# Kernel tuning notes

Measured on AMD Instinct MI355X. Metric: run time of the kernel, lower is better.

## Reference

```python
import jax, jax.numpy as jnp
from jax import lax
import numpy as np

D_MODEL = 1024
BATCH = 2
SEQ = 8192
DEPTH = 2
DEC_BATCH = 8
DEC_SEQ = 4096

GRID_W = 64
NA_HEAD_DIM = 32
NA_HEADS = D_MODEL // NA_HEAD_DIM
NA_ROWS = 8
NA_COLS = 16
NA_Q_COLS = 16
NA_K_COLS = NA_Q_COLS + NA_COLS
RWKV_HEAD_DIM = 64
RWKV_HEADS = D_MODEL // RWKV_HEAD_DIM
DECAY_LORA = 64
ICLR_LORA = 64
GATE_LORA = 160
GN_EPS = 64e-5
D_FF = 2816
N_EXPERTS = 8
TOP_K = 2
D_EXPERT = 3584
LN_EPS = 1e-5
N_EVEN = (DEPTH + 1) // 2
N_ODD = DEPTH // 2
ALPHA = (2 * DEPTH) ** 0.25
BETA = (8 * DEPTH) ** -0.25


def layer_norm(x, g, b):
    xf = x.astype(jnp.float32)
    xc = xf - jnp.mean(xf, axis=-1, keepdims=True)
    var = jnp.mean(xc * xc, axis=-1, keepdims=True)
    return (xc * lax.rsqrt(var + LN_EPS) * g.astype(jnp.float32) + b.astype(jnp.float32)).astype(x.dtype)


def _na_column_layout():
    n_cb = GRID_W // NA_Q_COLS
    q_cols = np.arange(GRID_W).reshape(n_cb, NA_Q_COLS)
    q_start = np.clip(q_cols - NA_COLS // 2, 0, GRID_W - NA_COLS)
    blk_start = np.clip(np.arange(n_cb) * NA_Q_COLS - NA_COLS // 2, 0, GRID_W - NA_K_COLS)
    key_cols = blk_start[:, None] + np.arange(NA_K_COLS)
    kc = key_cols[:, None, :]
    valid = (kc >= q_start[..., None]) & (kc < q_start[..., None] + NA_COLS)
    dc_idx = np.clip(kc - q_cols[..., None] + NA_COLS - 1, 0, 2 * NA_COLS - 2)
    return key_cols, valid, dc_idx


def neighbourhood_attention(x, w_qkv, rpb, w_o):
    b, l, d = x.shape
    rows = l // GRID_W
    kr = min(NA_ROWS, rows)
    n_cb = GRID_W // NA_Q_COLS
    key_cols, valid, dc_idx = _na_column_layout()
    qkv = jnp.einsum('bld,de->ble', x, w_qkv).reshape(b, rows, GRID_W, 3, NA_HEADS, NA_HEAD_DIM)
    q = qkv[:, :, :, 0] * (NA_HEAD_DIM ** -0.5)
    k = qkv[:, :, :, 1]
    v = qkv[:, :, :, 2]
    mask = np.broadcast_to(valid[:, :, None, :], (n_cb, NA_Q_COLS, kr, NA_K_COLS)).reshape(n_cb, NA_Q_COLS, kr * NA_K_COLS)

    def row_block(r):
        rs = jnp.clip(r - kr // 2, 0, rows - kr)
        q_r = lax.dynamic_index_in_dim(q, r, axis=1, keepdims=False).reshape(b, n_cb, NA_Q_COLS, NA_HEADS, NA_HEAD_DIM)

        def gather(t):
            t_r = lax.dynamic_slice_in_dim(t, rs, kr, axis=1)[:, :, key_cols]
            return jnp.moveaxis(t_r, 2, 1).reshape(b, n_cb, kr * NA_K_COLS, NA_HEADS, NA_HEAD_DIM)

        k_blk = gather(k)
        v_blk = gather(v)
        dr_idx = rs + jnp.arange(kr) - r + NA_ROWS - 1
        bias = rpb[:, dr_idx][:, :, dc_idx]
        bias = jnp.transpose(bias, (0, 2, 3, 1, 4)).reshape(NA_HEADS, n_cb, NA_Q_COLS, kr * NA_K_COLS)
        s = jnp.einsum('bcqhd,bckhd->bhcqk', q_r, k_blk).astype(jnp.float32) + bias.astype(jnp.float32)
        s = jnp.where(mask, s, -jnp.inf)
        p = jax.nn.softmax(s, axis=-1).astype(v.dtype)
        o = jnp.einsum('bhcqk,bckhd->bcqhd', p, v_blk)
        return o.reshape(b, GRID_W, d)

    out = lax.map(row_block, jnp.arange(rows))
    out = jnp.moveaxis(out, 0, 1).reshape(b, l, d)
    return jnp.einsum('bld,de->ble', out, w_o)


def _delta_rule_scan(r, w, k, v, a, bb, reverse):
    def step(S, inp):
        r_t, w_t, k_t, v_t, a_t, b_t = inp
        sa = jnp.einsum('bhvk,bhk->bhv', S, a_t)
        S = S * w_t[:, :, None, :] + sa[..., None] * b_t[:, :, None, :] + v_t[..., None] * k_t[:, :, None, :]
        return S, jnp.einsum('bhvk,bhk->bhv', S, r_t)
    s0 = jnp.zeros(r.shape[1:3] + (RWKV_HEAD_DIM, RWKV_HEAD_DIM), jnp.float32)
    _, y = lax.scan(step, s0, (r, w, k, v, a, bb), reverse=reverse)
    return jnp.moveaxis(y, 0, 1)


def rwkv7_bidirectional(x, mu, w_rkv, w0, w1, w2, a0, a1, a2, g1, g2, k_k, k_a, r_k, lnx_g, lnx_b, w_o):
    b, l, d = x.shape
    f32 = jnp.float32
    xp = jnp.pad(x, ((0, 0), (1, 1), (0, 0)))
    xx = 0.5 * (xp[:, :-2] + xp[:, 2:]) - x
    mix = lambda i: x + xx * mu[i]
    r, k, v = jnp.einsum('nbld,nde->nble', jnp.stack([mix(0), mix(2), mix(3)]), w_rkv)
    wl = w0[:, None, None, :] + jnp.einsum('zblr,zrd->zbld', jnp.tanh(jnp.einsum('bld,zdr->zblr', mix(1), w1)), w2)
    decay = jnp.exp(-jnp.exp(-jax.nn.softplus(-wl.astype(f32)) - 0.5))
    a = jax.nn.sigmoid((a0[:, None, None, :] + jnp.einsum('zblr,zrd->zbld', jnp.einsum('bld,zdr->zblr', mix(4), a1), a2)).astype(f32))
    g = jnp.einsum('blr,rd->bld', jax.nn.sigmoid(jnp.einsum('bld,dr->blr', mix(5), g1)), g2)
    heads = lambda t: t.reshape(t.shape[:-1] + (RWKV_HEADS, RWKV_HEAD_DIM))
    rf, kf, vf = heads(r.astype(f32)), heads(k.astype(f32)), heads(v.astype(f32))
    kk = heads(k.astype(f32) * k_k.astype(f32))
    kk = kk / jnp.maximum(jnp.sqrt(jnp.sum(kk * kk, axis=-1, keepdims=True)), 1e-12)
    a_h = heads(a)
    k_dir = kf[None] * (1.0 + (a_h - 1.0) * heads(k_a.astype(f32)))
    bb = kk[None] * a_h
    decay = heads(decay)
    tm = lambda t: jnp.moveaxis(t, 1, 0)
    r_t, v_t, na_t = tm(rf), tm(vf), tm(-kk)
    y_f = _delta_rule_scan(r_t, tm(decay[0]), tm(k_dir[0]), v_t, na_t, tm(bb[0]), reverse=False)
    y_b = _delta_rule_scan(r_t, tm(decay[1]), tm(k_dir[1]), v_t, na_t, tm(bb[1]), reverse=True)
    y = y_f + y_b
    yc = y - jnp.mean(y, axis=-1, keepdims=True)
    yn = (yc * lax.rsqrt(jnp.mean(yc * yc, axis=-1, keepdims=True) + GN_EPS)).reshape(b, l, d)
    yn = yn * lnx_g.astype(f32) + lnx_b.astype(f32)
    bonus = (jnp.sum(rf * (k_dir[0] + k_dir[1]) * r_k.astype(f32), axis=-1, keepdims=True) * vf).reshape(b, l, d)
    out = ((yn + bonus) * g.astype(f32)).astype(x.dtype)
    return jnp.einsum('bld,de->ble', out, w_o)


def swiglu(x, w_gate, w_up, w_down):
    h = jax.nn.silu(jnp.einsum('bld,df->blf', x, w_gate)) * jnp.einsum('bld,df->blf', x, w_up)
    return jnp.einsum('blf,fd->bld', h, w_down)


def moe_swiglu(x, w_router, b_router, w_gate, w_up, w_down):
    logits = jnp.einsum('bld,de->ble', x, w_router).astype(jnp.float32) + b_router.astype(jnp.float32)
    top_v, top_i = lax.top_k(logits, TOP_K)
    gates = jax.nn.softmax(top_v, axis=-1)
    combine = jnp.sum(jax.nn.one_hot(top_i, N_EXPERTS, dtype=jnp.float32) * gates[..., None], axis=-2).astype(x.dtype)
    out = jnp.zeros_like(x)
    for e in range(N_EXPERTS):
        out = out + combine[..., e:e + 1] * swiglu(x, w_gate[e], w_up[e], w_down[e])
    return out


def encoder_trunk(x, na_w_qkv, na_rpb, na_w_o, ffn_w_gate, ffn_w_up, ffn_w_down,
                  rwkv_mu, rwkv_w_rkv, rwkv_w0, rwkv_w1, rwkv_w2, rwkv_a0, rwkv_a1, rwkv_a2,
                  rwkv_g1, rwkv_g2, rwkv_k_k, rwkv_k_a, rwkv_r_k, rwkv_lnx_g, rwkv_lnx_b, rwkv_w_o,
                  moe_w_router, moe_b_router, moe_w_gate, moe_w_up, moe_w_down,
                  ln_mix_g, ln_mix_b, ln_ffn_g, ln_ffn_b):
    for i in range(DEPTH):
        j = i // 2
        if i % 2 == 0:
            h = neighbourhood_attention(x, na_w_qkv[j], na_rpb[j], na_w_o[j])
        else:
            h = rwkv7_bidirectional(x, rwkv_mu[j], rwkv_w_rkv[j], rwkv_w0[j], rwkv_w1[j], rwkv_w2[j],
                                    rwkv_a0[j], rwkv_a1[j], rwkv_a2[j], rwkv_g1[j], rwkv_g2[j],
                                    rwkv_k_k[j], rwkv_k_a[j], rwkv_r_k[j], rwkv_lnx_g[j], rwkv_lnx_b[j], rwkv_w_o[j])
        x = layer_norm(ALPHA * x + h, ln_mix_g[i], ln_mix_b[i])
        if i % 2 == 0:
            f = swiglu(x, ffn_w_gate[j], ffn_w_up[j], ffn_w_down[j])
        else:
            f = moe_swiglu(x, moe_w_router[j], moe_b_router[j], moe_w_gate[j], moe_w_up[j], moe_w_down[j])
        x = layer_norm(ALPHA * x + f, ln_ffn_g[i], ln_ffn_b[i])
    return x


def setup_inputs(seed: int = 0) -> dict:
    key = jax.random.key(seed)
    ks = iter(jax.random.split(key, 64))
    nrm = lambda shape, scale: jax.random.normal(next(ks), shape, jnp.float32) * scale
    D = D_MODEL
    s = D ** -0.5
    inp = {}
    inp['x_prompt'] = nrm((BATCH, SEQ, D), 1.0)
    inp['x_sample'] = nrm((DEC_BATCH, DEC_SEQ, D), 1.0)
    inp['na_w_qkv'] = jnp.concatenate([nrm((N_EVEN, D, D), s), nrm((N_EVEN, D, D), s), nrm((N_EVEN, D, D), s * BETA)], axis=-1)
    inp['na_rpb'] = nrm((N_EVEN, NA_HEADS, 2 * NA_ROWS - 1, 2 * NA_COLS - 1), 0.02)
    inp['na_w_o'] = nrm((N_EVEN, D, D), s * BETA)
    inp['ffn_w_gate'] = nrm((N_EVEN, D, D_FF), s * BETA)
    inp['ffn_w_up'] = nrm((N_EVEN, D, D_FF), s * BETA)
    inp['ffn_w_down'] = nrm((N_EVEN, D_FF, D), D_FF ** -0.5 * BETA)
    inp['rwkv_mu'] = jax.random.uniform(next(ks), (N_ODD, 6, D), jnp.float32)
    inp['rwkv_w_rkv'] = jnp.stack([nrm((N_ODD, D, D), s), nrm((N_ODD, D, D), s), nrm((N_ODD, D, D), s * BETA)], axis=1)
    inp['rwkv_w0'] = jnp.linspace(-6.0, -1.0, D, dtype=jnp.float32) + 0.5 + nrm((N_ODD, 2, D), 0.1)
    inp['rwkv_w1'] = nrm((N_ODD, 2, D, DECAY_LORA), s)
    inp['rwkv_w2'] = nrm((N_ODD, 2, DECAY_LORA, D), 0.1 * DECAY_LORA ** -0.5)
    inp['rwkv_a0'] = nrm((N_ODD, 2, D), 0.1)
    inp['rwkv_a1'] = nrm((N_ODD, 2, D, ICLR_LORA), s)
    inp['rwkv_a2'] = nrm((N_ODD, 2, ICLR_LORA, D), 0.1 * ICLR_LORA ** -0.5)
    inp['rwkv_g1'] = nrm((N_ODD, D, GATE_LORA), s)
    inp['rwkv_g2'] = nrm((N_ODD, GATE_LORA, D), GATE_LORA ** -0.5)
    inp['rwkv_k_k'] = 0.85 + nrm((N_ODD, D), 0.02)
    inp['rwkv_k_a'] = 1.0 + nrm((N_ODD, D), 0.02)
    inp['rwkv_r_k'] = nrm((N_ODD, RWKV_HEADS, RWKV_HEAD_DIM), 0.1)
    inp['rwkv_lnx_g'] = 1.0 + nrm((N_ODD, D), 0.02)
    inp['rwkv_lnx_b'] = nrm((N_ODD, D), 0.02)
    inp['rwkv_w_o'] = nrm((N_ODD, D, D), s * BETA)
    inp['moe_w_router'] = nrm((N_ODD, D, N_EXPERTS), s)
    inp['moe_b_router'] = nrm((N_ODD, N_EXPERTS), 0.01)
    inp['moe_w_gate'] = nrm((N_ODD, N_EXPERTS, D, D_EXPERT), s * BETA)
    inp['moe_w_up'] = nrm((N_ODD, N_EXPERTS, D, D_EXPERT), s * BETA)
    inp['moe_w_down'] = nrm((N_ODD, N_EXPERTS, D_EXPERT, D), D_EXPERT ** -0.5 * BETA)
    inp['ln_mix_g'] = 1.0 + nrm((DEPTH, D), 0.02)
    inp['ln_mix_b'] = nrm((DEPTH, D), 0.02)
    inp['ln_ffn_g'] = 1.0 + nrm((DEPTH, D), 0.02)
    inp['ln_ffn_b'] = nrm((DEPTH, D), 0.02)
    return inp
# ... rest of the reference not shown
```

## Files before the change

kernel.hip:

```cpp
#include <hip/hip_runtime.h>
#include <hip/hip_cooperative_groups.h>
#include <cstdio>
namespace cg = cooperative_groups;

#define LAS __attribute__((address_space(3)))
typedef unsigned short bf16_t;
typedef short bf16x8 __attribute__((ext_vector_type(8)));
typedef float f32x4 __attribute__((ext_vector_type(4)));
typedef float f32x16 __attribute__((ext_vector_type(16)));
typedef unsigned u32x4 __attribute__((ext_vector_type(4)));
typedef unsigned u32x2 __attribute__((ext_vector_type(2)));

constexpr int T = 49152, D = 1024;
constexpr float ALPHA = 1.41421356237309515f;
constexpr size_t SZ = (size_t)T * 1024 * 2;
constexpr size_t OFF_WRT = 0;
constexpr size_t OFF_W2T = OFF_WRT + 14680064;
constexpr size_t OFF_G2T = OFF_W2T + 524288;
constexpr size_t OFF_RWOT = OFF_G2T + 524288;
constexpr size_t OFF_CNT = OFF_RWOT + 2097152;
constexpr size_t OFF_TOKE = OFF_CNT + 256;
constexpr size_t OFF_TOKG = OFF_TOKE + 393216;
constexpr size_t OFF_TOKP = OFF_TOKG + 393216;
constexpr size_t OFF_ROWL = OFF_TOKP + 393216;
// ... 416 lines not shown
    int seq_row0, rows; if (R < 256) { seq_row0 = R & ~127; rows = 128; } else { seq_row0 = 256 + ((R - 256) & ~63); rows = 64; }
    const int r = R - seq_row0; int rs = r - 4; rs = rs < 0 ? 0 : rs; rs = rs > rows - 8 ? rows - 8 : rs;
    const int blk = (c == 0) ? 0 : (c == 1) ? 8 : (c == 2) ? 24 : 32;
    const int qcol = 16 * c + qi;
    const bf16x8 qf = *(const bf16x8*)(QK + (size_t)(R * 64 + qcol) * 2048 + h * 32 + g * 8);
    f32x4 s[8][2];
    const bf16_t* kbase = QK + ((size_t)(seq_row0 + rs) * 64 + blk + krho) * 2048 + 1024 + h * 32 + g * 8;
#pragma unroll
    for (int i = 0; i < 8; ++i)
#pragma unroll
      for (int hh = 0; hh < 2; ++hh) {
        const bf16x8 kf = *(const bf16x8*)(kbase + (size_t)(i * 64 + hh * 4) * 2048);
        s[i][hh] = __builtin_amdgcn_mfma_f32_16x16x32_bf16(kf, qf, (f32x4){0.f, 0.f, 0.f, 0.f}, 0, 0, 0);
      }
    if (rs - r == -4) {
#pragma unroll
      for (int i = 0; i < 8; ++i) { s[i][0] = s[i][0] + bias[i][0]; s[i][1] = s[i][1] + bias[i][1]; }
    } else {
      const float* ebr = eb + (rs - r + 7) * 512;
#pragma unroll
      for (int i = 0; i < 8; ++i) { s[i][0] = s[i][0] + *(const f32x4*)(ebr + i * 512); s[i][1] = s[i][1] + *(const f32x4*)(ebr + i * 512 + 4); }
    }
    float mx = -3.0e38f;
#pragma unroll
    for (int i = 0; i < 8; ++i)
#pragma unroll
      for (int hh = 0; hh < 2; ++hh) mx = fmaxf(fmaxf(mx, fmaxf(s[i][hh][0], s[i][hh][1])), fmaxf(s[i][hh][2], s[i][hh][3]));
    mx = fmaxf(mx, __shfl_xor(mx, 16)); mx = fmaxf(mx, __shfl_xor(mx, 32));
    float sum = 0.f;
#pragma unroll
    for (int i = 0; i < 8; ++i)
#pragma unroll
      for (int hh = 0; hh < 2; ++hh)
#pragma unroll
        for (int j = 0; j < 4; ++j) { const float e = __expf(s[i][hh][j] - mx); s[i][hh][j] = e; sum += e; }
    sum += __shfl_xor(sum, 16); sum += __shfl_xor(sum, 32);
    f32x4 o0 = {0.f, 0.f, 0.f, 0.f}, o1 = {0.f, 0.f, 0.f, 0.f};
#pragma unroll
    for (int i = 0; i < 8; ++i) {
      const u32x4 pu = pack8(s[i][0], s[i][1]); const bf16x8 pf = __builtin_bit_cast(bf16x8, pu);
      const bf16_t* vb = VT + (size_t)(seq_row0 + rs + i) * 65536 + (size_t)(h * 32 + qi) * 64 + blk + g * 8;
      const bf16x8 v0 = *(const bf16x8*)vb, v1 = *(const bf16x8*)(vb + 16 * 64);
      o0 = __builtin_amdgcn_mfma_f32_16x16x32_bf16(v0, pf, o0, 0, 0, 0);
      o1 = __builtin_amdgcn_mfma_f32_16x16x32_bf16(v1, pf, o1, 0, 0, 0);
    }
    const float inv = 1.f / sum;
    bf16_t* op = O + (size_t)(R * 64 + qcol) * 1024 + h * 32 + g * 4;
    u32x2 a, b; a[0] = cvt_pk_bf16(o0[0] * inv, o0[1] * inv); a[1] = cvt_pk_bf16(o0[2] * inv, o0[3] * inv); b[0] = cvt_pk_bf16(o1[0] * inv, o1[1] * inv); b[1] = cvt_pk_bf16(o1[2] * inv, o1[3] * inv);
    *(u32x2*)op = a; *(u32x2*)(op + 16) = b;
  }
}

constexpr int SC_WD = 0, SC_AA = 2048, SC_KD = 4096, SC_BB = 6144, SC_NA = 8192, SC_RR = 10240, SC_VV = 12288, SC_YO = 14336;
__device__ __forceinline__ void scan_chain(unsigned char* ws, LAS float* L, int chain) {
  const int tid = tid_(), wid = tid >> 6, lane = tid & 63;
  int h, z, Lq; size_t tok0;
  if (chain < 64) { h = (chain & 31) >> 1; z = chain & 1; Lq = 8192; tok0 = (size_t)(chain >> 5) * 8192; }
  else { const int c2 = chain - 64; h = (c2 & 31) >> 1; z = c2 & 1; Lq = 4096; tok0 = 16384 + (size_t)(c2 >> 5) * 4096; }
  const bf16_t* RKV = (const bf16_t*)(ws + OFF_RKV); const bf16_t* LBWA = (const bf16_t*)(ws + OFF_LBWA); const bf16_t* W2T = (const bf16_t*)(ws + OFF_W2T);
  bf16_t* Y = (bf16_t*)(ws + (z ? OFF_YB : OFF_YF)); float* bonus = (float*)(ws + OFF_BONUS);
  const int tk = tid >> 4, c4 = (tid & 15) * 4;
  const int vrow = wid * 8 + (lane >> 3), ko = lane & 7;
  const int mat = wid >> 1, ntile = wid & 1;
  const int ch0 = h * 64 + c4;
  const f32x4 kk4 = *(const f32x4*)(INP(18) + ch0), ka4 = *(const f32x4*)(INP(19) + ch0), rk4 = *(const f32x4*)(INP(20) + ch0);
  bf16x8 bfrag[4]; float bias0 = 0.f;
  if (wid < 4) { const int chb = h * 64 + ntile * 32 + (lane & 31);
#pragma unroll
    for (int ks = 0; ks < 4; ++ks) bfrag[ks] = *(const bf16x8*)(W2T + ((size_t)(mat * 2 + z) * 1024 + chb) * 64 + ks * 16 + (lane >> 5) * 8);
    bias0 = (mat ? INP(13) : INP(10))[z * 1024 + chb]; }
  const int nchunk = Lq / 32;
  u32x2 rawr, rawk, rawv; bf16x8 afrag[4];
  { const size_t tb = tok0 + (size_t)(z ? nchunk - 1 : 0) * 32; const bf16_t* rp = RKV + (tb + tk) * 3072 + ch0;
    rawr = *(const u32x2*)rp; rawk = *(const u32x2*)(rp + 1024); rawv = *(const u32x2*)(rp + 2048);
    if (wid < 4) {
#pragma unroll
      for (int ks = 0; ks < 4; ++ks) afrag[ks] = *(const bf16x8*)(LBWA + (tb + (lane & 31)) * 256 + mat * 128 + z * 64 + ks * 16 + (lane >> 5) * 8); } }
  float S[8];
#pragma unroll
  for (int j = 0; j < 8; ++j) S[j] = 0.f;
  for (int ci = 0; ci < nchunk; ++ci) {
    const size_t tb = tok0 + (size_t)(z ? nchunk - 1 - ci : ci) * 32;
    if (wid < 4) {
      f32x16 acc;
#pragma unroll
      for (int j = 0; j < 16; ++j) acc[j] = 0.f;
#pragma unroll
      for (int ks = 0; ks < 4; ++ks) acc = __builtin_amdgcn_mfma_f32_32x32x16_bf16(afrag[ks], bfrag[ks], acc, 0, 0, 0);
      LAS float* dst = L + (mat ? SC_AA : SC_WD) + ntile * 32 + (lane & 31);
#pragma unroll
      for (int rg = 0; rg < 16; ++rg) { const int row = (rg & 3) + 8 * (rg >> 2) + 4 * (lane >> 5); const float sg = sigmoidf_(acc[rg] + bias0);
        dst[row * 64] = mat ? sg : __expf(-0.60653065971263342f * sg); }
    }
    __syncthreads();
    {
      const float r4[4] = {bflo(rawr[0]), bfhi(rawr[0]), bflo(rawr[1]), bfhi(rawr[1])};
      const float k4[4] = {bflo(rawk[0]), bfhi(rawk[0]), bflo(rawk[1]), bfhi(rawk[1])};
      f32x4 kx; float ss = 0.f;
#pragma unroll
      for (int j = 0; j < 4; ++j) { kx[j] = k4[j] * kk4[j]; ss += kx[j] * kx[j]; }
      ss = red16(ss); const float inv = __builtin_amdgcn_rsqf(fmaxf(ss, 1e-24f));
      const f32x4 a4 = *(const LAS f32x4*)(L + SC_AA + tk * 64 + c4);
      f32x4 kd, bb, na, rr, vv; float bon = 0.f;
#pragma unroll
      for (int j = 0; j < 4; ++j) { const float kn = kx[j] * inv; kd[j] = k4[j] * (1.f + (a4[j] - 1.f) * ka4[j]); bb[j] = kn * a4[j]; na[j] = -kn; rr[j] = r4[j]; bon += r4[j] * kd[j] * rk4[j]; }
      vv[0] = bflo(rawv[0]); vv[1] = bfhi(rawv[0]); vv[2] = bflo(rawv[1]); vv[3] = bfhi(rawv[1]);
      *(LAS f32x4*)(L + SC_KD + tk * 64 + c4) = kd; *(LAS f32x4*)(L + SC_BB + tk * 64 + c4) = bb; *(LAS f32x4*)(L + SC_NA + tk * 64 + c4) = na;
      *(LAS f32x4*)(L + SC_RR + tk * 64 + c4) = rr; *(LAS f32x4*)(L + SC_VV + tk * 64 + c4) = vv;
      bon = red16(bon); if ((tid & 15) == 0) bonus[((tb + tk) * 16 + h) * 2 + z] = bon;
    }
    __syncthreads();
    if (ci + 1 < nchunk) { const size_t tn = tok0 + (size_t)(z ? nchunk - 2 - ci : ci + 1) * 32; const bf16_t* rp = RKV + (tn + tk) * 3072 + ch0;
      rawr = *(const u32x2*)rp; rawk = *(const u32x2*)(rp + 1024); rawv = *(const u32x2*)(rp + 2048);
      if (wid < 4) {
#pragma unroll
        for (int ks = 0; ks < 4; ++ks) afrag[ks] = *(const bf16x8*)(LBWA + (tn + (lane & 31)) * 256 + mat * 128 + z * 64 + ks * 16 + (lane >> 5) * 8); } }
    {
      typedef float f32x2 __attribute__((ext_vector_type(2)));
      const LAS float* base0 = L + ko * 8; const int sstep = z ? -64 : 64; const LAS float* bp = base0 + (z ? 31 * 64 : 0);
      const LAS float* vp = L + SC_VV + vrow + (z ? 31 * 64 : 0); LAS float* yp = L + SC_YO + vrow + (z ? 31 * 64 : 0);
      f32x4 cna0 = *(const LAS f32x4*)(bp + SC_NA), cna1 = *(const LAS f32x4*)(bp + SC_NA + 4), cw0 = *(const LAS f32x4*)(bp + SC_WD), cw1 = *(const LAS f32x4*)(bp + SC_WD + 4);
      f32x4 cb0 = *(const LAS f32x4*)(bp + SC_BB), cb1 = *(const LAS f32x4*)(bp + SC_BB + 4), cd0 = *(const LAS f32x4*)(bp + SC_KD), cd1 = *(const LAS f32x4*)(bp + SC_KD + 4);
      f32x4 cr0 = *(const LAS f32x4*)(bp + SC_RR), cr1 = *(const LAS f32x4*)(bp + SC_RR + 4); float cvv = *vp;
      f32x2 S0 = {S[0], S[1]}, S1 = {S[2], S[3]}, S2 = {S[4], S[5]}, S3 = {S[6], S[7]};
#define LO2(v) __builtin_shufflevector(v, v, 0, 1)
#define HI2(v) __builtin_shufflevector(v, v, 2, 3)
#pragma unroll 4
      for (int si = 0; si < 32; ++si) {
        f32x4 nna0, nna1, nw0, nw1, nb0, nb1, nd0, nd1, nr0, nr1; float nvv;
        const LAS float* bn = bp + ((si < 31) ? sstep : 0); const LAS float* vn = vp + ((si < 31) ? sstep : 0);
        nna0 = *(const LAS f32x4*)(bn + SC_NA); nna1 = *(const LAS f32x4*)(bn + SC_NA + 4); nw0 = *(const LAS f32x4*)(bn + SC_WD); nw1 = *(const LAS f32x4*)(bn + SC_WD + 4);
        nb0 = *(const LAS f32x4*)(bn + SC_BB); nb1 = *(const LAS f32x4*)(bn + SC_BB + 4); nd0 = *(const LAS f32x4*)(bn + SC_KD); nd1 = *(const LAS f32x4*)(bn + SC_KD + 4);
        nr0 = *(const LAS f32x4*)(bn + SC_RR); nr1 = *(const LAS f32x4*)(bn + SC_RR + 4); nvv = *vn;
        f32x2 p1 = S0 * LO2(cna0), p2 = S1 * HI2(cna0); p1 = S2 * LO2(cna1) + p1; p2 = S3 * HI2(cna1) + p2; p1 = p1 + p2;
        float sa = red8(p1[0] + p1[1]);
        const f32x2 sa2 = {sa, sa}, vv2 = {cvv, cvv};
        S0 = S0 * LO2(cw0) + (sa2 * LO2(cb0) + vv2 * LO2(cd0)); S1 = S1 * HI2(cw0) + (sa2 * HI2(cb0) + vv2 * HI2(cd0));
        S2 = S2 * LO2(cw1) + (sa2 * LO2(cb1) + vv2 * LO2(cd1)); S3 = S3 * HI2(cw1) + (sa2 * HI2(cb1) + vv2 * HI2(cd1));
        f32x2 q1 = S0 * LO2(cr0), q2 = S1 * HI2(cr0); q1 = S2 * LO2(cr1) + q1; q2 = S3 * HI2(cr1) + q2; q1 = q1 + q2;
        const float y = red8(q1[0] + q1[1]);
        if (ko == 0) *yp = y;
        cna0 = nna0; cna1 = nna1; cw0 = nw0; cw1 = nw1; cb0 = nb0; cb1 = nb1; cd0 = nd0; cd1 = nd1; cr0 = nr0; cr1 = nr1; cvv = nvv;
        bp = bn; vp = vn; yp += sstep;
      }
#undef LO2
#undef HI2
      S[0] = S0[0]; S[1] = S0[1]; S[2] = S1[0]; S[3] = S1[1]; S[4] = S2[0]; S[5] = S2[1]; S[6] = S3[0]; S[7] = S3[1];
    }
    __syncthreads();
    { const f32x4 yv = *(const LAS f32x4*)(L + SC_YO + tk * 64 + c4); u32x2 o; o[0] = cvt_pk_bf16(yv[0], yv[1]); o[1] = cvt_pk_bf16(yv[2], yv[3]);
      *(u32x2*)(Y + (tb + tk) * 1024 + ch0) = o; }
  }
  __syncthreads();
}

__global__ void __launch_bounds__(512, 2) mega(Params p) {
  cg::grid_group grid = cg::this_grid();
  LAS unsigned char* lds = (LAS unsigned char*)shm;
  LAS int* TS = (LAS int*)(lds + LDS_TS);
  unsigned char* ws = p.ws;
  { const unsigned* ka = (const unsigned*)__builtin_amdgcn_kernarg_segment_ptr(); if (threadIdx.x < 66) ((LAS unsigned*)(lds + LDS_TAB))[threadIdx.x] = ka[threadIdx.x]; }
  __syncthreads();
  const int G = gridDim.x, nw = G * 8;
  const long ngt = (long)G * 512;
#define PH_VARS const int tid = tid_(), lane = tid & 63, wid = tid >> 6, gw = blockIdx.x * 8 + wid; const long gt = (long)blockIdx.x * 512 + tid; (void)lane; (void)gw; (void)gt;
  float* X = p.X;

  { PH_VARS
  {
    int rot = 0; float* tile = (float*)shm;
    const float* wqkv = INP(2);
    rot = cvt_run(mkjob(wqkv, 3072, 1024, 1024, (bf16_t*)(ws + OFF_WQKT), 1024, 0, 0, nullptr, 0.17677669529663687f, 0), tile, rot);
    rot = cvt_run(mkjob(wqkv + 1024, 3072, 1024, 1024, (bf16_t*)(ws + OFF_WQKT), 1024, 1024, 0, nullptr, 1.f, 0), tile, rot);
    rot = cvt_run(mkjob(wqkv + 2048, 3072, 1024, 1024, (bf16_t*)(ws + OFF_WVT), 1024, 0, 0, nullptr, 1.f, 0), tile, rot);
    rot = cvt_run(mkjob(INP(4), 1024, 1024, 1024, (bf16_t*)(ws + OFF_WOT), 1024, 0, 0, nullptr, 1.f, 0), tile, rot);
    rot = cvt_run(mkjob(INP(5), 2816, 1024, 2816, (bf16_t*)(ws + OFF_WGUT), 1024, 0, 0, nullptr, 1.f, 1), tile, rot);
    rot = cvt_run(mkjob(INP(6), 2816, 1024, 2816, (bf16_t*)(ws + OFF_WGUT), 1024, 128, 0, nullptr, 1.f, 1), tile, rot);
    rot = cvt_run(mkjob(INP(7), 1024, 2816, 1024, (bf16_t*)(ws + OFF_WDT), 2816, 0, 0, nullptr, 1.f, 0), tile, rot);
    bf16_t* wrt = (bf16_t*)(ws + OFF_WRT); const float* mu = INP(8);
    for (int half = 0; half < 2; ++half) {
      const int c0 = half * 1024;
      rot = cvt_run(mkjob(INP(9), 1024, 1024, 1024, wrt, 2048, 0, c0, half ? mu + 0 * 1024 : nullptr, 1.f, 0), tile, rot);
      rot = cvt_run(mkjob(INP(9) + 1048576, 1024, 1024, 1024, wrt, 2048, 1024, c0, half ? mu + 2 * 1024 : nullptr, 1.f, 0), tile, rot);
      rot = cvt_run(mkjob(INP(9) + 2097152, 1024, 1024, 1024, wrt, 2048, 2048, c0, half ? mu + 3 * 1024 : nullptr, 1.f, 0), tile, rot);
      rot = cvt_run(mkjob(INP(11), 64, 1024, 64, wrt, 2048, 3072, c0, half ? mu + 1 * 1024 : nullptr, 1.f, 0), tile, rot);
      rot = cvt_run(mkjob(INP(11) + 65536, 64, 1024, 64, wrt, 2048, 3136, c0, half ? mu + 1 * 1024 : nullptr, 1.f, 0), tile, rot);
      rot = cvt_run(mkjob(INP(14), 64, 1024, 64, wrt, 2048, 3200, c0, half ? mu + 4 * 1024 : nullptr, 1.f, 0), tile, rot);
      rot = cvt_run(mkjob(INP(14) + 65536, 64, 1024, 64, wrt, 2048, 3264, c0, half ? mu + 4 * 1024 : nullptr, 1.f, 0), tile, rot);
      rot = cvt_run(mkjob(INP(16), 160, 1024, 160, wrt, 2048, 3328, c0, half ? mu + 5 * 1024 : nullptr, 1.f, 0), tile, rot);
    }
    rot = cvt_run(mkjob(nullptr, 0, 2048, 96, wrt, 2048, 3488, 0, nullptr, 1.f, 0), tile, rot);
    bf16_t* w2t = (bf16_t*)(ws + OFF_W2T);
    rot = cvt_run(mkjob(INP(12), 1024, 64, 1024, w2t, 64, 0, 0, nullptr, 1.f, 0), tile, rot);
    rot = cvt_run(mkjob(INP(12) + 65536, 1024, 64, 1024, w2t, 64, 1024, 0, nullptr, 1.f, 0), tile, rot);
    rot = cvt_run(mkjob(INP(15), 1024, 64, 1024, w2t, 64, 2048, 0, nullptr, 1.f, 0), tile, rot);
    rot = cvt_run(mkjob(INP(15) + 65536, 1024, 64, 1024, w2t, 64, 3072, 0, nullptr, 1.f, 0), tile, rot);
    rot = cvt_run(mkjob(INP(17), 1024, 160, 1024, (bf16_t*)(ws + OFF_G2T), 256, 0, 0, nullptr, 1.f, 0), tile, rot);
    rot = cvt_run(mkjob(nullptr, 0, 96, 1024, (bf16_t*)(ws + OFF_G2T), 256, 0, 160, nullptr, 1.f, 0), tile, rot);
    rot = cvt_run(mkjob(INP(23), 1024, 1024, 1024, (bf16_t*)(ws + OFF_RWOT), 1024, 0, 0, nullptr, 1.f, 0), tile, rot);
    bf16_t* xb = (bf16_t*)(ws + OFF_XB);
    { const float* x0 = INP(0); const float* x1 = INP(1);
    for (long i0 = gt; i0 < (long)T * 256; i0 += 4 * ngt) { f32x4 v[4];
#pragma unroll
      for (int u = 0; u < 4; ++u) { const long i = i0 + u * ngt; if (i < (long)T * 256) v[u] = (i < 16384L * 256) ? *(const f32x4*)(x0 + i * 4) : *(const f32x4*)(x1 + (i - 16384L * 256) * 4); }
// ... 19 lines not shown
  { Gemm g{(const bf16_t*)(ws + OFF_XB), (const bf16_t*)(ws + OFF_WQKT), 1024}; StaticOrder S; S.init(T, 2048); EpiStore E{(bf16_t*)(ws + OFF_QK), 2048}; gemm_phase(lds, g, S, E); }
  { Gemm g{(const bf16_t*)(ws + OFF_WVT), (const bf16_t*)(ws + OFF_XB), 1024}; StaticOrder S; S.init(1024, T); EpiVT E{(bf16_t*)(ws + OFF_VT)}; gemm_phase(lds, g, S, E); }
  }
  xcd_barrier(xb);
  { PH_VARS
  attn_phase((const bf16_t*)(ws + OFF_QK), (const bf16_t*)(ws + OFF_VT), (const float*)(ws + OFF_EB), (bf16_t*)(ws + OFF_O));
  }
  xcd_barrier(xb);
  { PH_VARS
  { Gemm g{(const bf16_t*)(ws + OFF_O), (const bf16_t*)(ws + OFF_WOT), 1024}; StaticOrder S; S.init(T, 1024); EpiResid E{X}; gemm_phase(lds, g, S, E); }
  }
  xcd_barrier(xb);
  { PH_VARS
  { bf16_t* xb = (bf16_t*)(ws + OFF_XB);
    for (int row = gw; row < T; row += 2 * nw) { const int rw1 = (row + nw < T) ? row + nw : row; f32x4 oo[2][4]; ln_row2(X + (size_t)row * 1024, X + (size_t)rw1 * 1024, INP(29), INP(30), lane, oo[0], oo[1]);
#pragma unroll
      for (int h = 0; h < 2; ++h) { const int rr = h ? rw1 : row;
#pragma unroll
        for (int k = 0; k < 4; ++k) { *(f32x4*)(X + (size_t)rr * 1024 + k * 256 + lane * 4) = oo[h][k]; u32x2 q; q[0] = cvt_pk_bf16(oo[h][k][0], oo[h][k][1]); q[1] = cvt_pk_bf16(oo[h][k][2], oo[h][k][3]); *(u32x2*)(xb + (size_t)rr * 1024 + k * 256 + lane * 4) = q; } } } }
  }
  xcd_barrier(xb);
  { PH_VARS
  { Gemm g{(const bf16_t*)(ws + OFF_XB), (const bf16_t*)(ws + OFF_WGUT), 1024}; StaticOrder S; S.init(T, 5632); EpiSwiglu E{(bf16_t*)(ws + OFF_H), 2816, 1 << 20, 0}; gemm_phase(lds, g, S, E); }
  }
  xcd_barrier(xb);
  { Gemm g{(const bf16_t*)(ws + OFF_H), (const bf16_t*)(ws + OFF_WDT), 2816}; StaticOrder S; S.init(T, 1024); EpiResid E{X}; gemm_phase(lds, g, S, E); }
  xcd_barrier(xb);
  { PH_VARS
  for (int row = gw; row < T; row += 2 * nw) { const int rw1 = (row + nw < T) ? row + nw : row; f32x4 oo[2][4]; ln_row2(X + (size_t)row * 1024, X + (size_t)rw1 * 1024, INP(31), INP(32), lane, oo[0], oo[1]);
#pragma unroll
    for (int h = 0; h < 2; ++h)
#pragma unroll
      for (int k = 0; k < 4; ++k) *(f32x4*)(X + (size_t)(h ? rw1 : row) * 1024 + k * 256 + lane * 4) = oo[h][k]; }
  }
  xcd_barrier(xb);
  { PH_VARS
  { bf16_t* xb2 = (bf16_t*)(ws + OFF_XB2);
    for (int row = gw; row < T; row += nw) {
      const int s0 = row < 16384 ? (row & ~8191) : 16384 + ((row - 16384) & ~4095), len = row < 16384 ? 8192 : 4096;
      const bool hm = row > s0, hp = row < s0 + len - 1;
#pragma unroll
      for (int k = 0; k < 4; ++k) { const size_t off = (size_t)row * 1024 + k * 256 + lane * 4; const f32x4 x = *(const f32x4*)(X + off);
        const f32x4 xm = hm ? *(const f32x4*)(X + off - 1024) : (f32x4){0.f, 0.f, 0.f, 0.f}, xp = hp ? *(const f32x4*)(X + off + 1024) : (f32x4){0.f, 0.f, 0.f, 0.f};
        const f32x4 xx = (xm + xp) * 0.5f - x; u32x2 a, b; a[0] = cvt_pk_bf16(x[0], x[1]); a[1] = cvt_pk_bf16(x[2], x[3]); b[0] = cvt_pk_bf16(xx[0], xx[1]); b[1] = cvt_pk_bf16(xx[2], xx[3]);
        bf16_t* dp = xb2 + (size_t)row * 2048 + k * 256 + lane * 4; *(u32x2*)dp = a; *(u32x2*)(dp + 1024) = b; } } }
  }
  xcd_barrier(xb);
  { PH_VARS
  { Gemm g{(const bf16_t*)(ws + OFF_XB2), (const bf16_t*)(ws + OFF_WRT), 2048}; StaticOrder S; S.init(T, 3584); EpiRwkv E{(bf16_t*)(ws + OFF_RKV), (bf16_t*)(ws + OFF_LBWA), (bf16_t*)(ws + OFF_LBG)}; gemm_phase(lds, g, S, E); }
  }
  xcd_barrier(xb);
  { PH_VARS
  { LAS float* L = (LAS float*)lds; const int b = blockIdx.x;
    const int first = (G > 64 && b >= 64) ? 64 + (b - 64) : b, stride = (G > 64) ? (b < 64 ? 1000 : G - 64) : G;
    for (int ch = first; ch < 320; ch += stride) scan_chain(ws, L, ch); }
  }
  xcd_barrier(xb);
  { PH_VARS
  { bf16_t* yf = (bf16_t*)(ws + OFF_YF); const bf16_t* yb = (const bf16_t*)(ws + OFF_YB); const bf16_t* rkv = (const bf16_t*)(ws + OFF_RKV); const float* bonus = (const float*)(ws + OFF_BONUS);
    for (int row = gw; row < T; row += nw) {
      const size_t off = (size_t)row * 1024 + lane * 16; const u32x4 a0 = *(const u32x4*)(yf + off), a1 = *(const u32x4*)(yf + off + 8), b0 = *(const u32x4*)(yb + off), b1 = *(const u32x4*)(yb + off + 8);
      const u32x4 v0 = *(const u32x4*)(rkv + (size_t)row * 3072 + 2048 + lane * 16), v1 = *(const u32x4*)(rkv + (size_t)row * 3072 + 2048 + lane * 16 + 8);
      float y[16], vv[16]; float s = 0.f;
#pragma unroll
      for (int j = 0; j < 4; ++j) { y[2 * j] = bflo(a0[j]) + bflo(b0[j]); y[2 * j + 1] = bfhi(a0[j]) + bfhi(b0[j]); y[8 + 2 * j] = bflo(a1[j]) + bflo(b1[j]); y[8 + 2 * j + 1] = bfhi(a1[j]) + bfhi(b1[j]);
        vv[2 * j] = bflo(v0[j]); vv[2 * j + 1] = bfhi(v0[j]); vv[8 + 2 * j] = bflo(v1[j]); vv[8 + 2 * j + 1] = bfhi(v1[j]); }
#pragma unroll
      for (int j = 0; j < 16; ++j) s += y[j];
      const float mean = red4(s) * (1.f / 64.f); float q = 0.f;
#pragma unroll
      for (int j = 0; j < 16; ++j) { y[j] -= mean; q += y[j] * y[j]; }
      const float rstd = rsqrtf(red4(q) * (1.f / 64.f) + 64e-5f);
      const float* bp = bonus + ((size_t)row * 16 + (lane >> 2)) * 2; const float bsum = bp[0] + bp[1];
      u32x4 o0, o1;
#pragma unroll
      for (int j = 0; j < 4; ++j) { const f32x4 gg = *(const f32x4*)(INP(21) + lane * 16 + j * 4), bb = *(const f32x4*)(INP(22) + lane * 16 + j * 4); float t[4];
#pragma unroll
        for (int e = 0; e < 4; ++e) t[e] = y[j * 4 + e] * rstd * gg[e] + bb[e] + bsum * vv[j * 4 + e];
        const unsigned lo = cvt_pk_bf16(t[0], t[1]), hi = cvt_pk_bf16(t[2], t[3]);
        if (j < 2) { o0[2 * j] = lo; o0[2 * j + 1] = hi; } else { o1[2 * (j - 2)] = lo; o1[2 * (j - 2) + 1] = hi; } }
      *(u32x4*)(yf + off) = o0; *(u32x4*)(yf + off + 8) = o1; } }
  }
  xcd_barrier(xb);
  { PH_VARS
  { Gemm g{(const bf16_t*)(ws + OFF_LBG), (const bf16_t*)(ws + OFF_G2T), 256}; StaticOrder S; S.init(T, 1024); EpiMulPre E{(bf16_t*)(ws + OFF_YF)}; gemm_phase(lds, g, S, E); }
  }
  xcd_barrier(xb);
  { PH_VARS
  { Gemm g{(const bf16_t*)(ws + OFF_YF), (const bf16_t*)(ws + OFF_RWOT), 1024}; StaticOrder S; S.init(T, 1024); EpiResid E{X}; gemm_phase(lds, g, S, E); }
  }
  xcd_barrier(xb);
  { PH_VARS
  { bf16_t* xb = (bf16_t*)(ws + OFF_XBM); int* cnt = (int*)(ws + OFF_CNT); int* tokE = (int*)(ws + OFF_TOKE); float* tokG = (float*)(ws + OFF_TOKG); int* tokP = (int*)(ws + OFF_TOKP);
    const float* wr = INP(24); const float* br = INP(25);
    LAS int* lc = (LAS int*)(lds + 100000);
    if (tid < 16) lc[tid] = 0;
    __syncthreads();
    for (int row = gw; row < T; row += nw) { f32x4 o[4]; ln_row(X + (size_t)row * 1024, INP(29) + 1024, INP(30) + 1024, lane, o);
      float lg[8];
#pragma unroll
      for (int e = 0; e < 8; ++e) lg[e] = 0.f;
#pragma unroll
      for (int k = 0; k < 4; ++k) {
#pragma unroll
        for (int j = 0; j < 4; ++j) { const float* wp = wr + (size_t)(k * 256 + lane * 4 + j) * 8; const f32x4 wa = *(const f32x4*)wp, wb = *(const f32x4*)(wp + 4); const float xv = o[k][j];
          lg[0] += xv * wa[0]; lg[1] += xv * wa[1]; lg[2] += xv * wa[2]; lg[3] += xv * wa[3]; lg[4] += xv * wb[0]; lg[5] += xv * wb[1]; lg[6] += xv * wb[2]; lg[7] += xv * wb[3]; }
        *(f32x4*)(X + (size_t)row * 1024 + k * 256 + lane * 4) = o[k] * ALPHA; u32x2 q; q[0] = cvt_pk_bf16(o[k][0], o[k][1]); q[1] = cvt_pk_bf16(o[k][2], o[k][3]); *(u32x2*)(xb + (size_t)row * 1024 + k * 256 + lane * 4) = q; }
#pragma unroll
// ... 81 lines not shown
```

Before: 8.219 ms.

## Split RWKV scan across half-blocks and pair short chains per block

Restructures the bidirectional RWKV scan phase so each block runs two 256-thread groups. Each long chain (8192 tokens) is split across two blocks by value-row halves, and two short chains (4096 tokens) share one block. The aim is to balance per-block work across the 256-block grid and shorten the critical path of the longest chains. The trade-off is that the per-chunk decay/ICLR MFMA and preprocessing are duplicated across split blocks, and lockstep barriers are added for groups with unequal chunk counts.

New measurement: 7.769 ms. 5.5% less time.

```diff
diff --git a/kernel.hip b/kernel.hip
--- a/kernel.hip
+++ b/kernel.hip
@@ -492,36 +492,86 @@
 }
 
 constexpr int SC_WD = 0, SC_AA = 2048, SC_KD = 4096, SC_BB = 6144, SC_NA = 8192, SC_RR = 10240, SC_VV = 12288, SC_YO = 14336;
-__device__ __forceinline__ void scan_chain(unsigned char* ws, LAS float* L, int chain) {
-  const int tid = tid_(), wid = tid >> 6, lane = tid & 63;
+typedef float f32x2 __attribute__((ext_vector_type(2)));
+#define LO2(v) __builtin_shufflevector(v, v, 0, 1)
+#define HI2(v) __builtin_shufflevector(v, v, 2, 3)
+template <int NR> __device__ __forceinline__ void scan_steps(LAS float* L, int z, int vrow, int ko, f32x2 (&St)[2][4]) {
+  const int sstep = z ? -64 : 64; const LAS float* bp = L + ko * 8 + (z ? 31 * 64 : 0);
+  const LAS float* vp = L + SC_VV + vrow + (z ? 31 * 64 : 0); LAS float* yp = L + SC_YO + vrow + (z ? 31 * 64 : 0);
+  f32x4 c[10]; float cv[NR];
+  c[0] = *(const LAS f32x4*)(bp + SC_NA); c[1] = *(const LAS f32x4*)(bp + SC_NA + 4); c[2] = *(const LAS f32x4*)(bp + SC_WD); c[3] = *(const LAS f32x4*)(bp + SC_WD + 4);
+  c[4] = *(const LAS f32x4*)(bp + SC_BB); c[5] = *(const LAS f32x4*)(bp + SC_BB + 4); c[6] = *(const LAS f32x4*)(bp + SC_KD); c[7] = *(const LAS f32x4*)(bp + SC_KD + 4);
+  c[8] = *(const LAS f32x4*)(bp + SC_RR); c[9] = *(const LAS f32x4*)(bp + SC_RR + 4);
+#pragma unroll
+  for (int r = 0; r < NR; ++r) cv[r] = vp[r];
+#pragma unroll 4
+  for (int si = 0; si < 32; ++si) {
+    f32x4 n[10]; float nv[NR];
+    const LAS float* bn = bp + ((si < 31) ? sstep : 0); const LAS float* vn = vp + ((si < 31) ? sstep : 0);
+    n[0] = *(const LAS f32x4*)(bn + SC_NA); n[1] = *(const LAS f32x4*)(bn + SC_NA + 4); n[2] = *(const LAS f32x4*)(bn + SC_WD); n[3] = *(const LAS f32x4*)(bn + SC_WD + 4);
+    n[4] = *(const LAS f32x4*)(bn + SC_BB); n[5] = *(const LAS f32x4*)(bn + SC_BB + 4); n[6] = *(const LAS f32x4*)(bn + SC_KD); n[7] = *(const LAS f32x4*)(bn + SC_KD + 4);
+    n[8] = *(const LAS f32x4*)(bn + SC_RR); n[9] = *(const LAS f32x4*)(bn + SC_RR + 4);
+#pragma unroll
+    for (int r = 0; r < NR; ++r) nv[r] = vn[r];
+    float sa[NR], yy[NR];
+#pragma unroll
+    for (int r = 0; r < NR; ++r) { f32x2 p1 = St[r][0] * LO2(c[0]), p2 = St[r][1] * HI2(c[0]); p1 = St[r][2] * LO2(c[1]) + p1; p2 = St[r][3] * HI2(c[1]) + p2; p1 = p1 + p2; sa[r] = p1[0] + p1[1]; }
+#pragma unroll
+    for (int r = 0; r < NR; ++r) sa[r] = red8(sa[r]);
+#pragma unroll
+    for (int r = 0; r < NR; ++r) { const f32x2 s2 = {sa[r], sa[r]}, v2 = {cv[r], cv[r]};
+      St[r][0] = St[r][0] * LO2(c[2]) + (s2 * LO2(c[4]) + v2 * LO2(c[6])); St[r][1] = St[r][1] * HI2(c[2]) + (s2 * HI2(c[4]) + v2 * HI2(c[6]));
+      St[r][2] = St[r][2] * LO2(c[3]) + (s2 * LO2(c[5]) + v2 * LO2(c[7])); St[r][3] = St[r][3] * HI2(c[3]) + (s2 * HI2(c[5]) + v2 * HI2(c[7])); }
+#pragma unroll
+    for (int r = 0; r < NR; ++r) { f32x2 q1 = St[r][0] * LO2(c[8]), q2 = St[r][1] * HI2(c[8]); q1 = St[r][2] * LO2(c[9]) + q1; q2 = St[r][3] * HI2(c[9]) + q2; q1 = q1 + q2; yy[r] = q1[0] + q1[1]; }
+#pragma unroll
+    for (int r = 0; r < NR; ++r) yy[r] = red8(yy[r]);
+    if (ko == 0) {
+#pragma unroll
+      for (int r = 0; r < NR; ++r) yp[r] = yy[r]; }
+#pragma unroll
+    for (int j = 0; j < 10; ++j) c[j] = n[j];
+#pragma unroll
+    for (int r = 0; r < NR; ++r) cv[r] = nv[r];
+    bp = bn; vp = vn; yp += sstep;
+  }
+}
+__device__ __forceinline__ int chain_chunks(int chain) { return chain < 0 ? 0 : (chain < 64 ? 256 : 128); }
+__device__ __forceinline__ void scan_block(unsigned char* ws, LAS float* Lall, int chainA, int modeA, int rbA, int chainB, int modeB, int rbB) {
+  const int tid = tid_(), wid = tid >> 6, lane = tid & 63, grp = wid >> 2, gw4 = wid & 3, gtid = tid & 255;
+  const int chain = grp ? chainB : chainA, mode = grp ? modeB : modeA, rowbase = grp ? rbB : rbA;
+  LAS float* L = Lall + grp * 16384;
+  const int nA = chain_chunks(chainA), nB = chain_chunks(chainB), nloop = nA > nB ? nA : nB;
+  const int cc = chain < 0 ? 0 : chain;
   int h, z, Lq; size_t tok0;
-  if (chain < 64) { h = (chain & 31) >> 1; z = chain & 1; Lq = 8192; tok0 = (size_t)(chain >> 5) * 8192; }
-  else { const int c2 = chain - 64; h = (c2 & 31) >> 1; z = c2 & 1; Lq = 4096; tok0 = 16384 + (size_t)(c2 >> 5) * 4096; }
+  if (cc < 64) { h = (cc & 31) >> 1; z = cc & 1; Lq = 8192; tok0 = (size_t)(cc >> 5) * 8192; }
+  else { const int c2 = cc - 64; h = (c2 & 31) >> 1; z = c2 & 1; Lq = 4096; tok0 = 16384 + (size_t)(c2 >> 5) * 4096; }
+  const int nchunk = chain < 0 ? 0 : Lq / 32;
   const bf16_t* RKV = (const bf16_t*)(ws + OFF_RKV); const bf16_t* LBWA = (const bf16_t*)(ws + OFF_LBWA); const bf16_t* W2T = (const bf16_t*)(ws + OFF_W2T);
   bf16_t* Y = (bf16_t*)(ws + (z ? OFF_YB : OFF_YF)); float* bonus = (float*)(ws + OFF_BONUS);
-  const int tk = tid >> 4, c4 = (tid & 15) * 4;
-  const int vrow = wid * 8 + (lane >> 3), ko = lane & 7;
-  const int mat = wid >> 1, ntile = wid & 1;
-  const int ch0 = h * 64 + c4;
-  const f32x4 kk4 = *(const f32x4*)(INP(18) + ch0), ka4 = *(const f32x4*)(INP(19) + ch0), rk4 = *(const f32x4*)(INP(20) + ch0);
-  bf16x8 bfrag[4]; float bias0 = 0.f;
-  if (wid < 4) { const int chb = h * 64 + ntile * 32 + (lane & 31);
-#pragma unroll
-    for (int ks = 0; ks < 4; ++ks) bfrag[ks] = *(const bf16x8*)(W2T + ((size_t)(mat * 2 + z) * 1024 + chb) * 64 + ks * 16 + (lane >> 5) * 8);
-    bias0 = (mat ? INP(13) : INP(10))[z * 1024 + chb]; }
-  const int nchunk = Lq / 32;
-  u32x2 rawr, rawk, rawv; bf16x8 afrag[4];
-  { const size_t tb = tok0 + (size_t)(z ? nchunk - 1 : 0) * 32; const bf16_t* rp = RKV + (tb + tk) * 3072 + ch0;
-    rawr = *(const u32x2*)rp; rawk = *(const u32x2*)(rp + 1024); rawv = *(const u32x2*)(rp + 2048);
-    if (wid < 4) {
-#pragma unroll
-      for (int ks = 0; ks < 4; ++ks) afrag[ks] = *(const bf16x8*)(LBWA + (tb + (lane & 31)) * 256 + mat * 128 + z * 64 + ks * 16 + (lane >> 5) * 8); } }
-  float S[8];
-#pragma unroll
-  for (int j = 0; j < 8; ++j) S[j] = 0.f;
-  for (int ci = 0; ci < nchunk; ++ci) {
-    const size_t tb = tok0 + (size_t)(z ? nchunk - 1 - ci : ci) * 32;
-    if (wid < 4) {
+  const int tk = gtid >> 3, c8 = (gtid & 7) * 8, ch0 = h * 64 + c8;
+  const int ko = lane & 7, vl = lane >> 3, vrow = mode ? rowbase + gw4 * 8 + vl : gw4 * 16 + vl * 2;
+  const int mat = gw4 >> 1, ntile = gw4 & 1;
+  const f32x4 kk0 = *(const f32x4*)(INP(18) + ch0), kk1 = *(const f32x4*)(INP(18) + ch0 + 4), ka0 = *(const f32x4*)(INP(19) + ch0), ka1 = *(const f32x4*)(INP(19) + ch0 + 4);
+  const f32x4 rk0 = *(const f32x4*)(INP(20) + ch0), rk1 = *(const f32x4*)(INP(20) + ch0 + 4);
+  bf16x8 bfrag[4]; const int chb = h * 64 + ntile * 32 + (lane & 31);
+#pragma unroll
+  for (int ks = 0; ks < 4; ++ks) bfrag[ks] = *(const bf16x8*)(W2T + ((size_t)(mat * 2 + z) * 1024 + chb) * 64 + ks * 16 + (lane >> 5) * 8);
+  const float bias0 = (mat ? INP(13) : INP(10))[z * 1024 + chb];
+  u32x4 rawr, rawk, rawv; bf16x8 afrag[4];
+  { const size_t tb = tok0 + (size_t)(z ? (nchunk > 0 ? nchunk - 1 : 0) : 0) * 32; const bf16_t* rp = RKV + (tb + tk) * 3072 + ch0;
+    rawr = *(const u32x4*)rp; rawk = *(const u32x4*)(rp + 1024); rawv = *(const u32x4*)(rp + 2048);
+#pragma unroll
+    for (int ks = 0; ks < 4; ++ks) afrag[ks] = *(const bf16x8*)(LBWA + (tb + (lane & 31)) * 256 + mat * 128 + z * 64 + ks * 16 + (lane >> 5) * 8); }
+  f32x2 St[2][4];
+#pragma unroll
+  for (int r = 0; r < 2; ++r)
+#pragma unroll
+    for (int j = 0; j < 4; ++j) St[r][j] = (f32x2){0.f, 0.f};
+  for (int ci = 0; ci < nloop; ++ci) {
+    const bool act = ci < nchunk;
+    const size_t tb = tok0 + (size_t)(act ? (z ? nchunk - 1 - ci : ci) : 0) * 32;
+    if (act) {
       f32x16 acc;
 #pragma unroll
       for (int j = 0; j < 16; ++j) acc[j] = 0.f;
@@ -533,63 +583,39 @@
         dst[row * 64] = mat ? sg : __expf(-0.60653065971263342f * sg); }
     }
     __syncthreads();
-    {
-      const float r4[4] = {bflo(rawr[0]), bfhi(rawr[0]), bflo(rawr[1]), bfhi(rawr[1])};
-      const float k4[4] = {bflo(rawk[0]), bfhi(rawk[0]), bflo(rawk[1]), bfhi(rawk[1])};
-      f32x4 kx; float ss = 0.f;
-#pragma unroll
-      for (int j = 0; j < 4; ++j) { kx[j] = k4[j] * kk4[j]; ss += kx[j] * kx[j]; }
-      ss = red16(ss); const float inv = __builtin_amdgcn_rsqf(fmaxf(ss, 1e-24f));
-      const f32x4 a4 = *(const LAS f32x4*)(L + SC_AA + tk * 64 + c4);
-      f32x4 kd, bb, na, rr, vv; float bon = 0.f;
-#pragma unroll
-      for (int j = 0; j < 4; ++j) { const float kn = kx[j] * inv; kd[j] = k4[j] * (1.f + (a4[j] - 1.f) * ka4[j]); bb[j] = kn * a4[j]; na[j] = -kn; rr[j] = r4[j]; bon += r4[j] * kd[j] * rk4[j]; }
-      vv[0] = bflo(rawv[0]); vv[1] = bfhi(rawv[0]); vv[2] = bflo(rawv[1]); vv[3] = bfhi(rawv[1]);
-      *(LAS f32x4*)(L + SC_KD + tk * 64 + c4) = kd; *(LAS f32x4*)(L + SC_BB + tk * 64 + c4) = bb; *(LAS f32x4*)(L + SC_NA + tk * 64 + c4) = na;
-      *(LAS f32x4*)(L + SC_RR + tk * 64 + c4) = rr; *(LAS f32x4*)(L + SC_VV + tk * 64 + c4) = vv;
-      bon = red16(bon); if ((tid & 15) == 0) bonus[((tb + tk) * 16 + h) * 2 + z] = bon;
-    }
-    __syncthreads();
-    if (ci + 1 < nchunk) { const size_t tn = tok0 + (size_t)(z ? nchunk - 2 - ci : ci + 1) * 32; const bf16_t* rp = RKV + (tn + tk) * 3072 + ch0;
-      rawr = *(const u32x2*)rp; rawk = *(const u32x2*)(rp + 1024); rawv = *(const u32x2*)(rp + 2048);
-      if (wid < 4) {
-#pragma unroll
-        for (int ks = 0; ks < 4; ++ks) afrag[ks] = *(const bf16x8*)(LBWA + (tn + (lane & 31)) * 256 + mat * 128 + z * 64 + ks * 16 + (lane >> 5) * 8); } }
-    {
-      typedef float f32x2 __attribute__((ext_vector_type(2)));
-      const LAS float* base0 = L + ko * 8; const int sstep = z ? -64 : 64; const LAS float* bp = base0 + (z ? 31 * 64 : 0);
-      const LAS float* vp = L + SC_VV + vrow + (z ? 31 * 64 : 0); LAS float* yp = L + SC_YO + vrow + (z ? 31 * 64 : 0);
-      f32x4 cna0 = *(const LAS f32x4*)(bp + SC_NA), cna1 = *(const LAS f32x4*)(bp + SC_NA + 4), cw0 = *(const LAS f32x4*)(bp + SC_WD), cw1 = *(const LAS f32x4*)(bp + SC_WD + 4);
-      f32x4 cb0 = *(const LAS f32x4*)(bp + SC_BB), cb1 = *(const LAS f32x4*)(bp + SC_BB + 4), cd0 = *(const LAS f32x4*)(bp + SC_KD), cd1 = *(const LAS f32x4*)(bp + SC_KD + 4);
-      f32x4 cr0 = *(const LAS f32x4*)(bp + SC_RR), cr1 = *(const LAS f32x4*)(bp + SC_RR + 4); float cvv = *vp;
-      f32x2 S0 = {S[0], S[1]}, S1 = {S[2], S[3]}, S2 = {S[4], S[5]}, S3 = {S[6], S[7]};
-#define LO2(v) __builtin_shufflevector(v, v, 0, 1)
-#define HI2(v) __builtin_shufflevector(v, v, 2, 3)
-#pragma unroll 4
-      for (int si = 0; si < 32; ++si) {
-        f32x4 nna0, nna1, nw0, nw1, nb0, nb1, nd0, nd1, nr0, nr1; float nvv;
-        const LAS float* bn = bp + ((si < 31) ? sstep : 0); const LAS float* vn = vp + ((si < 31) ? sstep : 0);
-        nna0 = *(const LAS f32x4*)(bn + SC_NA); nna1 = *(const LAS f32x4*)(bn + SC_NA + 4); nw0 = *(const LAS f32x4*)(bn + SC_WD); nw1 = *(const LAS f32x4*)(bn + SC_WD + 4);
-        nb0 = *(const LAS f32x4*)(bn + SC_BB); nb1 = *(const LAS f32x4*)(bn + SC_BB + 4); nd0 = *(const LAS f32x4*)(bn + SC_KD); nd1 = *(const LAS f32x4*)(bn + SC_KD + 4);
-        nr0 = *(const LAS f32x4*)(bn + SC_RR); nr1 = *(const LAS f32x4*)(bn + SC_RR + 4); nvv = *vn;
-        f32x2 p1 = S0 * LO2(cna0), p2 = S1 * HI2(cna0); p1 = S2 * LO2(cna1) + p1; p2 = S3 * HI2(cna1) + p2; p1 = p1 + p2;
-        float sa = red8(p1[0] + p1[1]);
-        const f32x2 sa2 = {sa, sa}, vv2 = {cvv, cvv};
-        S0 = S0 * LO2(cw0) + (sa2 * LO2(cb0) + vv2 * LO2(cd0)); S1 = S1 * HI2(cw0) + (sa2 * HI2(cb0) + vv2 * HI2(cd0));
-        S2 = S2 * LO2(cw1) + (sa2 * LO2(cb1) + vv2 * LO2(cd1)); S3 = S3 * HI2(cw1) + (sa2 * HI2(cb1) + vv2 * HI2(cd1));
-        f32x2 q1 = S0 * LO2(cr0), q2 = S1 * HI2(cr0); q1 = S2 * LO2(cr1) + q1; q2 = S3 * HI2(cr1) + q2; q1 = q1 + q2;
-        const float y = red8(q1[0] + q1[1]);
-        if (ko == 0) *yp = y;
-        cna0 = nna0; cna1 = nna1; cw0 = nw0; cw1 = nw1; cb0 = nb0; cb1 = nb1; cd0 = nd0; cd1 = nd1; cr0 = nr0; cr1 = nr1; cvv = nvv;
-        bp = bn; vp = vn; yp += sstep;
-      }
-#undef LO2
-#undef HI2
-      S[0] = S0[0]; S[1] = S0[1]; S[2] = S1[0]; S[3] = S1[1]; S[4] = S2[0]; S[5] = S2[1]; S[6] = S3[0]; S[7] = S3[1];
-    }
-    __syncthreads();
-    { const f32x4 yv = *(const LAS f32x4*)(L + SC_YO + tk * 64 + c4); u32x2 o; o[0] = cvt_pk_bf16(yv[0], yv[1]); o[1] = cvt_pk_bf16(yv[2], yv[3]);
-      *(u32x2*)(Y + (tb + tk) * 1024 + ch0) = o; }
+    if (act) {
+      float r8[8], k8[8], kx[8]; float ss = 0.f;
+#pragma unroll
+      for (int j = 0; j < 4; ++j) { r8[2 * j] = bflo(rawr[j]); r8[2 * j + 1] = bfhi(rawr[j]); k8[2 * j] = bflo(rawk[j]); k8[2 * j + 1] = bfhi(rawk[j]); }
+#pragma unroll
+      for (int j = 0; j < 8; ++j) { kx[j] = k8[j] * (j < 4 ? kk0[j & 3] : kk1[j & 3]); ss += kx[j] * kx[j]; }
+      ss = red8(ss); const float inv = __builtin_amdgcn_rsqf(fmaxf(ss, 1e-24f));
+      const f32x4 a0 = *(const LAS f32x4*)(L + SC_AA + tk * 64 + c8), a1 = *(const LAS f32x4*)(L + SC_AA + tk * 64 + c8 + 4);
+      f32x4 kd[2], bb[2], na[2], rr[2], vv[2]; float bon = 0.f;
+#pragma unroll
+      for (int j = 0; j < 8; ++j) { const float a = (j < 4 ? a0[j & 3] : a1[j & 3]), kav = (j < 4 ? ka0[j & 3] : ka1[j & 3]), rkv = (j < 4 ? rk0[j & 3] : rk1[j & 3]);
+        const float kn = kx[j] * inv, kdv = k8[j] * (1.f + (a - 1.f) * kav); kd[j >> 2][j & 3] = kdv; bb[j >> 2][j & 3] = kn * a; na[j >> 2][j & 3] = -kn; rr[j >> 2][j & 3] = r8[j]; bon += r8[j] * kdv * rkv; }
+#pragma unroll
+      for (int j = 0; j < 4; ++j) { vv[j >> 1][(j & 1) * 2] = bflo(rawv[j]); vv[j >> 1][(j & 1) * 2 + 1] = bfhi(rawv[j]); }
+      LAS float* lp = L + tk * 64 + c8;
+      *(LAS f32x4*)(lp + SC_KD) = kd[0]; *(LAS f32x4*)(lp + SC_KD + 4) = kd[1]; *(LAS f32x4*)(lp + SC_BB) = bb[0]; *(LAS f32x4*)(lp + SC_BB + 4) = bb[1];
+      *(LAS f32x4*)(lp + SC_NA) = na[0]; *(LAS f32x4*)(lp + SC_NA + 4) = na[1]; *(LAS f32x4*)(lp + SC_RR) = rr[0]; *(LAS f32x4*)(lp + SC_RR + 4) = rr[1];
+      *(LAS f32x4*)(lp + SC_VV) = vv[0]; *(LAS f32x4*)(lp + SC_VV + 4) = vv[1];
+      bon = red8(bon); if ((gtid & 7) == 0 && rowbase == 0) bonus[((tb + tk) * 16 + h) * 2 + z] = bon;
+    }
+    __syncthreads();
+    if (act && ci + 1 < nchunk) { const size_t tn = tok0 + (size_t)(z ? nchunk - 2 - ci : ci + 1) * 32; const bf16_t* rp = RKV + (tn + tk) * 3072 + ch0;
+      rawr = *(const u32x4*)rp; rawk = *(const u32x4*)(rp + 1024); rawv = *(const u32x4*)(rp + 2048);
+#pragma unroll
+      for (int ks = 0; ks < 4; ++ks) afrag[ks] = *(const bf16x8*)(LBWA + (tn + (lane & 31)) * 256 + mat * 128 + z * 64 + ks * 16 + (lane >> 5) * 8); }
+    if (act) { if (mode) scan_steps<1>(L, z, vrow, ko, St); else scan_steps<2>(L, z, vrow, ko, St); }
+    __syncthreads();
+    if (act) {
+      if (mode) { const int c4 = rowbase + (gtid & 7) * 4; const f32x4 yv = *(const LAS f32x4*)(L + SC_YO + tk * 64 + c4); u32x2 o; o[0] = cvt_pk_bf16(yv[0], yv[1]); o[1] = cvt_pk_bf16(yv[2], yv[3]);
+        *(u32x2*)(Y + (tb + tk) * 1024 + h * 64 + c4) = o; }
+      else { const f32x4 y0 = *(const LAS f32x4*)(L + SC_YO + tk * 64 + c8), y1 = *(const LAS f32x4*)(L + SC_YO + tk * 64 + c8 + 4);
+        *(u32x4*)(Y + (tb + tk) * 1024 + ch0) = pack8(y0, y1); }
+    }
   }
   __syncthreads();
 }
@@ -715,8 +741,13 @@
   xcd_barrier(xb);
   { PH_VARS
   { LAS float* L = (LAS float*)lds; const int b = blockIdx.x;
-    const int first = (G > 64 && b >= 64) ? 64 + (b - 64) : b, stride = (G > 64) ? (b < 64 ? 1000 : G - 64) : G;
-    for (int ch = first; ch < 320; ch += stride) scan_chain(ws, L, ch); }
+    for (int round = 0; round < 320; ++round) {
+      int cA, mA = 0, rA = 0, cB = -1;
+      if (G == 256) { if (round > 0) break; if (b < 128) { cA = b >> 1; mA = 1; rA = (b & 1) * 32; } else { cA = 64 + (b - 128) * 2; cB = cA + 1; } }
+      else { cA = b + round * G; if (cA >= 320) break; }
+      scan_block(ws, L, cA, mA, rA, cB, 0, 0);
+    }
+  }
   }
   xcd_barrier(xb);
   { PH_VARS
```
